# Kernel tuning notes

Hardware: AMD Instinct MI355X
Metric: run time of the kernel (lower is better)

## Reference

```python
"""Hybrid parallel-branch decoder trunk (2 layers).

Each layer: x <- x + W_o( sum_g sigmoid(gate_g(u)) * P_g(branch_g(u)) ),  u = RMSNorm(x)
            x <- x + W_down( relu(W_up RMSNorm(x))^2 )
Branches (all causal, all reading the same u through ONE combined input projection):
  A: gated short convolution  B * conv3(C * x_in)            (8 groups x 64 channels)
  B: gated linear attention (GLA), chunked, low-rank forget gate (4 heads, dk=64, dv=128)
  C: sliding-window GQA (window 128) with per-head sinks, QK-norm and partial rotary
     (8 query heads, 2 kv heads, head_dim 64)
Inputs: x (BATCH, SEQ, D_MODEL) float32, positions (BATCH, SEQ) int32, per-layer weights
stacked on a leading DEPTH axis. Output: (BATCH, SEQ, D_MODEL).
"""
import jax, jax.numpy as jnp
from jax import lax
import numpy as np

D_MODEL = 1024
BATCH = 16
SEQ = 2048
DEPTH = 2

CONV_GROUPS = 8
CONV_GROUP_DIM = 64
CONV_DIM = CONV_GROUPS * CONV_GROUP_DIM
CONV_WIDTH = 3
GLA_HEADS = 4
GLA_DK = 64
GLA_DV = 128
GLA_RANK = 16
GLA_TAU = 16.0
GLA_CHUNK = 64
SWA_HEADS = 8
SWA_KV_HEADS = 2
SWA_HEAD_DIM = 64
SWA_WINDOW = 128
SWA_BLOCK = 128
ROPE_THETA = 500000.0
ROPE_DIM = SWA_HEAD_DIM // 4
N_BRANCHES = 3
BRANCH_WIDTH = 512
D_FF = 4 * D_MODEL
NORM_EPS = 1e-6
SPLITS = (CONV_DIM, CONV_DIM, CONV_DIM,
          GLA_HEADS * GLA_DK, GLA_HEADS * GLA_DK, GLA_HEADS * GLA_DV, GLA_HEADS * GLA_DV, GLA_RANK,
          SWA_HEADS * SWA_HEAD_DIM, SWA_KV_HEADS * SWA_HEAD_DIM, SWA_KV_HEADS * SWA_HEAD_DIM,
          N_BRANCHES * D_MODEL)
N_IN = sum(SPLITS)


def rms_norm(x, w):
    x32 = x.astype(jnp.float32)
    y = x32 * lax.rsqrt(jnp.mean(x32 * x32, axis=-1, keepdims=True) + NORM_EPS)
    return (y * w.astype(jnp.float32)).astype(x.dtype)


def short_conv_mixer(cx, cb, cc, conv_w, conv_b):
    u = cc * cx
    y = lax.conv_general_dilated(
        u, conv_w[:, None, :], window_strides=(1,), padding=[(CONV_WIDTH - 1, 0)],
        dimension_numbers=('NWC', 'WIO', 'NWC'), feature_group_count=CONV_DIM)
    return cb * (y + conv_b)


def gla_mixer(q, k, v, r, a, wa2, ba, onorm_w):
    f32 = jnp.float32
    Bsz, S, _ = q.shape
    N, L = S // GLA_CHUNK, GLA_CHUNK

    def heads(t, d):
        return t.reshape(Bsz, N, L, GLA_HEADS, d).transpose(0, 3, 1, 2, 4)

    q = heads(q.astype(f32) * GLA_DK ** -0.5, GLA_DK)
    k = heads(k.astype(f32), GLA_DK)
    v = heads(v.astype(f32), GLA_DV)
    glog = jax.nn.log_sigmoid((a @ wa2 + ba).astype(f32)) / GLA_TAU
    b = jnp.cumsum(heads(glog, GLA_DK), axis=3)
    b_last = b[:, :, :, -1:, :]
    q_in = q * jnp.exp(b)
    k_in = k * jnp.exp(-b)
    k_end = k * jnp.exp(b_last - b)
    causal = jnp.tril(jnp.ones((L, L), dtype=bool))
    att = jnp.where(causal, jnp.einsum('bhnid,bhnjd->bhnij', q_in, k_in), 0.0)
    o_intra = jnp.einsum('bhnij,bhnjv->bhniv', att, v)
    chunk_kv = jnp.einsum('bhnjd,bhnjv->bhndv', k_end, v)
    chunk_decay = jnp.exp(b_last[:, :, :, 0, :])

    def step(state, inp):
        kv_n, dec_n = inp
        return dec_n[..., None] * state + kv_n, state

    init = jnp.zeros((Bsz, GLA_HEADS, GLA_DK, GLA_DV), f32)
    _, states = lax.scan(step, init, (jnp.moveaxis(chunk_kv, 2, 0), jnp.moveaxis(chunk_decay, 2, 0)))
    states = jnp.moveaxis(states, 0, 2)
    o = o_intra + jnp.einsum('bhnid,bhndv->bhniv', q_in, states)
    o = o.transpose(0, 2, 3, 1, 4).reshape(Bsz, S, GLA_HEADS, GLA_DV)
    o = rms_norm(o, onorm_w).reshape(Bsz, S, GLA_HEADS * GLA_DV)
    return (o * jax.nn.silu(r.astype(f32))).astype(r.dtype)


def rope_partial(x, cos, sin):
    half = ROPE_DIM // 2
    x1, x2, rest = x[..., :half], x[..., half:ROPE_DIM], x[..., ROPE_DIM:]
    return jnp.concatenate([x1 * cos - x2 * sin, x2 * cos + x1 * sin, rest], axis=-1)


def with_prev_block(t):
    pad = ((0, 0), (1, 0)) + ((0, 0),) * (t.ndim - 2)
    prev = jnp.pad(t, pad)[:, :-1]
    return jnp.concatenate([prev, t], axis=2)


def swa_mixer(q, k, v, positions, qn_w, kn_w, sinks):
    f32 = jnp.float32
    Bsz, S, _ = q.shape
    G = SWA_HEADS // SWA_KV_HEADS
    N, T = S // SWA_BLOCK, SWA_BLOCK
    q = rms_norm(q.reshape(Bsz, S, SWA_HEADS, SWA_HEAD_DIM).astype(f32), qn_w)
    k = rms_norm(k.reshape(Bsz, S, SWA_KV_HEADS, SWA_HEAD_DIM).astype(f32), kn_w)
    v = v.reshape(Bsz, S, SWA_KV_HEADS, SWA_HEAD_DIM).astype(f32)
    inv_freq = ROPE_THETA ** (-jnp.arange(0, ROPE_DIM, 2, dtype=f32) / ROPE_DIM)
    ang = positions.astype(f32)[..., None] * inv_freq
    cos, sin = jnp.cos(ang)[:, :, None, :], jnp.sin(ang)[:, :, None, :]
    q = rope_partial(q, cos, sin) * SWA_HEAD_DIM ** -0.5
    k = rope_partial(k, cos, sin)
    qb = q.reshape(Bsz, N, T, SWA_KV_HEADS, G, SWA_HEAD_DIM)
    kw = with_prev_block(k.reshape(Bsz, N, T, SWA_KV_HEADS, SWA_HEAD_DIM))
    vw = with_prev_block(v.reshape(Bsz, N, T, SWA_KV_HEADS, SWA_HEAD_DIM))
    s = jnp.einsum('bnqkgd,bnckd->bkgnqc', qb, kw)
    qpos = jnp.arange(N)[:, None] * T + jnp.arange(T)[None, :]
    kpos = (jnp.arange(N)[:, None] - 1) * T + jnp.arange(2 * T)[None, :]
    diff = qpos[:, :, None] - kpos[:, None, :]
    mask = (diff >= 0) & (diff < SWA_WINDOW) & (kpos[:, None, :] >= 0)
    s = jnp.where(mask, s, -jnp.inf)
    sink = sinks.astype(f32).reshape(SWA_KV_HEADS, G)[None, :, :, None, None, None]
    m = jnp.maximum(jnp.max(s, axis=-1, keepdims=True), sink)
    p = jnp.exp(s - m)
    denom = jnp.sum(p, axis=-1, keepdims=True) + jnp.exp(sink - m)
    o = jnp.einsum('bkgnqc,bnckd->bkgnqd', p, vw) / denom
    o = o.transpose(0, 3, 4, 1, 2, 5).reshape(Bsz, S, SWA_HEADS * SWA_HEAD_DIM)
    return o


def setup_inputs(seed: int = 0) -> dict:
    key = jax.random.key(seed)
    ks = jax.random.split(key, 20)
    f32 = jnp.float32
    nrm = lambda k, shape, scale: jax.random.normal(k, shape, f32) * scale
    x = jax.random.normal(ks[0], (BATCH, SEQ, D_MODEL), f32)
    positions = jnp.broadcast_to(jnp.arange(SEQ, dtype=jnp.int32)[None, :], (BATCH, SEQ))
    return {
        "x": x,
        "positions": positions,
        "norm1_w": 1.0 + nrm(ks[1], (DEPTH, D_MODEL), 0.02),
        "w_in": nrm(ks[2], (DEPTH, D_MODEL, N_IN), D_MODEL ** -0.5),
        "conv_w": nrm(ks[3], (DEPTH, CONV_WIDTH, CONV_DIM), CONV_WIDTH ** -0.5),
        "conv_b": nrm(ks[4], (DEPTH, CONV_DIM), 0.02),
        "gla_wa2": nrm(ks[5], (DEPTH, GLA_RANK, GLA_HEADS * GLA_DK), GLA_RANK ** -0.5),
        "gla_ba": nrm(ks[6], (DEPTH, GLA_HEADS * GLA_DK), 0.1),
        "gla_onorm_w": 1.0 + nrm(ks[7], (DEPTH, GLA_DV), 0.02),
        "q_norm_w": 1.0 + nrm(ks[8], (DEPTH, SWA_HEAD_DIM), 0.02),
        "k_norm_w": 1.0 + nrm(ks[9], (DEPTH, SWA_HEAD_DIM), 0.02),
        "sinks": nrm(ks[10], (DEPTH, SWA_HEADS), 0.5),
        "w_branch": nrm(ks[11], (DEPTH, N_BRANCHES, BRANCH_WIDTH, D_MODEL), BRANCH_WIDTH ** -0.5),
        "w_o": nrm(ks[12], (DEPTH, D_MODEL, D_MODEL), D_MODEL ** -0.5),
        "norm2_w": 1.0 + nrm(ks[13], (DEPTH, D_MODEL), 0.02),
        "w_up": nrm(ks[14], (DEPTH, D_MODEL, D_FF), D_MODEL ** -0.5),
        "w_down": nrm(ks[15], (DEPTH, D_FF, D_MODEL), D_FF ** -0.5),
    }


def reference(x, positions, norm1_w, w_in, conv_w, conv_b, gla_wa2, gla_ba, gla_onorm_w,
              q_norm_w, k_norm_w, sinks, w_branch, w_o, norm2_w, w_up, w_down):
    Bsz, S, D = x.shape
    split_idx = np.cumsum(SPLITS)[:-1].tolist()
    for l in range(DEPTH):
        u = rms_norm(x, norm1_w[l])
        proj = u @ w_in[l]
        (cx, cb, cc, gq, gk, gv, gr, ga, sq, sk, sv, gates) = jnp.split(proj, split_idx, axis=-1)
        ya = short_conv_mixer(cx, cb, cc, conv_w[l], conv_b[l])
        yb = gla_mixer(gq, gk, gv, gr, ga, gla_wa2[l], gla_ba[l], gla_onorm_w[l])
        yc = swa_mixer(sq, sk, sv, positions, q_norm_w[l], k_norm_w[l], sinks[l])
        ybr = jnp.stack([ya.astype(x.dtype), yb.astype(x.dtype), yc.astype(x.dtype)], axis=2)
        branch = jnp.einsum('bsgc,gcd->bsgd', ybr, w_branch[l])
        gate = jax.nn.sigmoid(gates.reshape(Bsz, S, N_BRANCHES, D))
        mixed = jnp.sum(gate * branch, axis=2)
        x = x + mixed @ w_o[l]
        h = rms_norm(x, norm2_w[l])
        x = x + jnp.square(jax.nn.relu(h @ w_up[l])) @ w_down[l]
    return x
```

## Files before the change

### kernel.hip

```cpp
#include <hip/hip_runtime.h>
#include <hip/hip_cooperative_groups.h>
#include <cstdio>
#include <cstdint>
namespace cg = cooperative_groups;

#define LAS __attribute__((address_space(3)))
typedef unsigned short bf16_t;
typedef short bf16x8 __attribute__((ext_vector_type(8)));
typedef float f32x4 __attribute__((ext_vector_type(4)));
typedef unsigned u32x4 __attribute__((ext_vector_type(4)));
typedef unsigned u32x2 __attribute__((ext_vector_type(2)));
typedef int i32x4 __attribute__((ext_vector_type(4)));
typedef int i32x8 __attribute__((ext_vector_type(8)));

constexpr int M = 32768, SEQ = 2048, D = 1024, NPROJ = 4096, NGATE = 3072, DFF = 4096, NIN = 6928, YW = 1536;
constexpr float EPS = 1e-6f;
constexpr int C_CX = 0, C_CB = 512, C_CC = 1024, C_GQ = 1536, C_GK = 1792, C_GV = 2048, C_GR = 2560, C_Z = 3072, C_SQ = 3328, C_SK = 3840, C_SV = 3968;
constexpr size_t MiB = 1u << 20;
constexpr size_t WS_SSA = 0, WS_SSB = 1 * MiB, WS_DEC = 2 * MiB, WS_WIN = 4 * MiB, WS_WG = 12 * MiB, WS_WBR = 18 * MiB, WS_WO = 21 * MiB, WS_WUP = 23 * MiB, WS_WDN = 31 * MiB;
constexpr size_t WS_XB = 40 * MiB, WS_Y = 104 * MiB, WS_S = 200 * MiB, WS_PROJ = 232 * MiB, WS_MIXED = WS_PROJ + 192 * MiB, WS_END = 496 * MiB;
constexpr int LDS_BYTES = 147456;
constexpr size_t DO_W1 = 32 * MiB, DO_AGG = 68 * MiB, DO_PC = 76 * MiB, DO_AGGD = 77 * MiB, WS_WDN1 = 488 * MiB;

typedef float f32x2_t __attribute__((ext_vector_type(2))); typedef __bf16 bf16x2_t __attribute__((ext_vector_type(2)));
// ... 55 lines not shown
    const unsigned ldsw = (unsigned)wid * 1024u;
    const int aoff = lds_byte(wr * 64 + fr, fq * 8), boff = lds_byte(wc * 32 + fr, fq * 8);
#define PG8_SA(b, h) (((b) * 2 + (h)) * HTB)
#define PG8_SB(b, h) ((4 + (b) * 2 + (h)) * HTB)
#define PG8_STAGE(bufoff, gbase, voff) do { _Pragma("unroll") for (int _i = 0; _i < 2; ++_i) \
        __builtin_amdgcn_global_load_lds((const unsigned*)((const char*)(gbase) + (voff)[_i]), (LAS unsigned*)(lds + (bufoff) + ldsw + _i * 8192), 16, 0, 0); } while (0)
#define PG8_LDA(dst, b, h) do { _Pragma("unroll") for (int m = 0; m < 4; ++m) _Pragma("unroll") for (int k = 0; k < 2; ++k) dst[m][k] = *(const LAS bf16x8*)(lds + PG8_SA(b, h) + aoff + m * 2048 + k * 1024); } while (0)
#define PG8_LDB(dst, b, h) do { _Pragma("unroll") for (int n = 0; n < 2; ++n) _Pragma("unroll") for (int k = 0; k < 2; ++k) dst[n][k] = *(const LAS bf16x8*)(lds + PG8_SB(b, h) + boff + n * 2048 + k * 1024); } while (0)
#define PG8_MMA(ai, bj, At, Bt) do { __builtin_amdgcn_s_setprio(1); _Pragma("unroll") for (int m = 0; m < 4; ++m) _Pragma("unroll") for (int n = 0; n < 2; ++n) { \
        if constexpr (FP8) { const i32x8 b8_ = __builtin_shufflevector(__builtin_bit_cast(i32x4, Bt[n][0]), __builtin_bit_cast(i32x4, Bt[n][1]), 0, 1, 2, 3, 4, 5, 6, 7); \
            const i32x8 a8_ = __builtin_shufflevector(__builtin_bit_cast(i32x4, At[m][0]), __builtin_bit_cast(i32x4, At[m][1]), 0, 1, 2, 3, 4, 5, 6, 7); \
            asm volatile("v_mfma_scale_f32_16x16x128_f8f6f4 %0, %1, %2, %0, %3, %3 op_sel_hi:[0,0,0]" : "+v"(acc[ai][bj][m][n]) : "v"(b8_), "v"(a8_), "v"(sc8_)); } \
        else { _Pragma("unroll") for (int k = 0; k < 2; ++k) acc[ai][bj][m][n] = __builtin_amdgcn_mfma_f32_16x16x32_bf16(Bt[n][k], At[m][k], acc[ai][bj][m][n], 0, 0, 0); } } \
        __builtin_amdgcn_s_setprio(0); } while (0)
#define PG8_WAIT_V(n) asm volatile("s_waitcnt vmcnt(" #n ")" ::: "memory")
#define PG8_WAIT_L(n) asm volatile("s_waitcnt lgkmcnt(" #n ")" ::: "memory")
#define PG8_BAR __builtin_amdgcn_s_barrier()
#define PG8_SCHED __builtin_amdgcn_sched_barrier(0)
    Unit cur, nxt; int ui = 0;
    if (!S.next(0, cur)) return;
    f32x4 acc[2][2][4][2];
#pragma unroll
    for (int a = 0; a < 2; ++a)
#pragma unroll
        for (int b = 0; b < 2; ++b)
#pragma unroll
            for (int m = 0; m < 4; ++m)
#pragma unroll
                for (int n = 0; n < 2; ++n) acc[a][b][m][n] = (f32x4){0.f, 0.f, 0.f, 0.f};
    bf16x8 At[4][2], B0[2][2], B1[2][2];
    const int sc8_ = 0x7f7f7f7f;
    (void)sc8_;
    const char* cA; const char* cB; S.ptrs(g, cur, cA, cB);
    u32x4 itmp[2][4][2];
    if constexpr (Epi::INIT) E.init_load(itmp, cur, wr, wc, fr, fq);
    PG8_STAGE(PG8_SB(0, 0), cB, voffB); PG8_STAGE(PG8_SB(0, 1), cB + hstepB, voffB); PG8_STAGE(PG8_SA(0, 0), cA, voffA); PG8_STAGE(PG8_SA(0, 1), cA + hstepA, voffA);
    E.table_fill(lds, S, tid);
    if (wr == 1) PG8_BAR;
    PG8_WAIT_V(2); PG8_BAR;
    PG8_STAGE(PG8_SB(1, 0), cB + kstep, voffB); PG8_STAGE(PG8_SA(1, 0), cA + kstep, voffA); PG8_STAGE(PG8_SB(1, 1), cB + hstepB + kstep, voffB);
    PG8_WAIT_V(6); PG8_BAR;
    if constexpr (Epi::INIT) E.init_apply(acc, itmp);
    for (;;) {
        const bool has_next = S.next(ui + 1, nxt);
        const char* nA = cA; const char* nB = cB; if (has_next) S.ptrs(g, nxt, nA, nB);
#pragma nounroll
        for (int t = 0; t < nt; t += 2) {
            const bool last = (t == nt - 2);
            const char* a1 = cA + (size_t)(t + 1) * kstep;
            const char* a2 = last ? nA : cA + (size_t)(t + 2) * kstep; const char* b2 = last ? nB : cB + (size_t)(t + 2) * kstep;
            const char* a3 = a2 + kstep; const char* b3 = b2 + kstep;
            PG8_LDB(B0, 0, 0); PG8_LDB(B1, 0, 1); PG8_SCHED; PG8_LDA(At, 0, 0); PG8_STAGE(PG8_SA(1, 1), a1 + hstepA, voffA);
            PG8_WAIT_V(8); PG8_WAIT_L(0); PG8_BAR; PG8_MMA(0, 0, At, B0); PG8_MMA(0, 1, At, B1); PG8_BAR; PG8_SCHED;
            PG8_LDA(At, 0, 1); PG8_STAGE(PG8_SB(0, 0), b2, voffB); PG8_STAGE(PG8_SB(0, 1), b2 + hstepB, voffB); PG8_STAGE(PG8_SA(0, 0), a2, voffA);
            PG8_WAIT_V(8); PG8_WAIT_L(0); PG8_BAR; PG8_MMA(1, 0, At, B0); PG8_MMA(1, 1, At, B1); PG8_BAR; PG8_SCHED;
            PG8_LDB(B0, 1, 0); PG8_LDB(B1, 1, 1); PG8_SCHED; PG8_LDA(At, 1, 0); PG8_STAGE(PG8_SA(0, 1), a2 + hstepA, voffA);
            PG8_WAIT_V(8); PG8_WAIT_L(0); PG8_BAR; PG8_MMA(0, 0, At, B0); PG8_MMA(0, 1, At, B1); PG8_BAR; PG8_SCHED;
            PG8_LDA(At, 1, 1); PG8_STAGE(PG8_SB(1, 0), b3, voffB); PG8_STAGE(PG8_SB(1, 1), b3 + hstepB, voffB); PG8_STAGE(PG8_SA(1, 0), a3, voffA);
            PG8_WAIT_V(8); PG8_WAIT_L(0); PG8_BAR; PG8_MMA(1, 0, At, B0); PG8_MMA(1, 1, At, B1); PG8_BAR; PG8_SCHED;
        }
        if (wr == 0) PG8_BAR;
        if constexpr (FP8) asm volatile("s_nop 15\n\ts_nop 15" ::: "memory");
        E(acc, cur, wr, wc, fr, fq, ui, lds);
        if (!has_next) break;
        if (!E.keep_acc(cur)) {
#pragma unroll
        for (int a = 0; a < 2; ++a)
#pragma unroll
            for (int b = 0; b < 2; ++b)
#pragma unroll
                for (int m = 0; m < 4; ++m)
#pragma unroll
                    for (int n = 0; n < 2; ++n) acc[a][b][m][n] = (f32x4){0.f, 0.f, 0.f, 0.f};
        }
        cur = nxt; cA = nA; cB = nB; ++ui;
        if (wr == 1) PG8_BAR;
    }
    PG8_WAIT_V(0);
    PG8_BAR;
#undef PG8_SA
#undef PG8_SB
#undef PG8_STAGE
#undef PG8_LDA
#undef PG8_LDB
#undef PG8_MMA
#undef PG8_WAIT_V
#undef PG8_WAIT_L
#undef PG8_BAR
#undef PG8_SCHED
}

__device__ __forceinline__ u32x4 pack8(const f32x4 v0, const f32x4 v1) { u32x4 w; w.x = cvt_pk_bf16(v0[0], v0[1]); w.y = cvt_pk_bf16(v0[2], v0[3]); w.z = cvt_pk_bf16(v1[0], v1[1]); w.w = cvt_pk_bf16(v1[2], v1[3]); return w; }
constexpr int RSTD_OFF = 131072 + 1024;
#define LOAD_RSTD(rs, tab, ui, wr, fr) float rs[2][4]; { const LAS float* t_ = (tab) + (ui) * 256 + (wr) * 64 + (fr); \
    _Pragma("unroll") for (int ai = 0; ai < 2; ++ai) _Pragma("unroll") for (int m = 0; m < 4; ++m) rs[ai][m] = t_[ai * HALF + m * 16]; }
template <class Sched>
__device__ __forceinline__ void rstd_table_fill(LAS unsigned char* lds, const float* ss, const Sched& S, int tid) {
    LAS float* tab = (LAS float*)(lds + RSTD_OFF);
    const int t = tid & 255, half = tid >> 8;
#pragma unroll
    for (int i = 0; i < 4; ++i) { Unit u; const int ui = i * 2 + half;
        if (S.next(ui, u)) tab[ui * 256 + t] = rsqrtf(ss[u.pm * BM + t] * (1.0f / 1024.0f) + EPS); }
    __syncthreads();
}

struct EpiProj {
    static constexpr bool PERM = true, INIT = false;
    bf16_t* O; const float* ss; const float* ba;
    __device__ __forceinline__ bool keep_acc(const Unit&) const { return false; }
    template <class Sched_> __device__ __forceinline__ void table_fill(LAS unsigned char* lds, const Sched_& S, int tid) const { rstd_table_fill(lds, ss, S, tid); }
    __device__ __forceinline__ void operator()(f32x4 (&acc)[2][2][4][2], const Unit& u, int wr, int wc, int fr, int fq, int ui, LAS unsigned char* lds) const {
        const int row0 = u.pm * BM + wr * 64 + fr, col0 = u.pn * BM + wc * 32 + 8 * fq;
        const bool isz = (u.pn == 12);
        LOAD_RSTD(rs, (const LAS float*)(lds + RSTD_OFF), ui, wr, fr)
        f32x4 bz[2][2];
#pragma unroll
        for (int bj = 0; bj < 2; ++bj)
#pragma unroll
            for (int n = 0; n < 2; ++n) bz[bj][n] = isz ? *(const f32x4*)(ba + (col0 - C_Z) + bj * HALF + 4 * n) : (f32x4){0.f, 0.f, 0.f, 0.f};
#pragma unroll
        for (int ai = 0; ai < 2; ++ai)
#pragma unroll
            for (int m = 0; m < 4; ++m) { const int row = row0 + ai * HALF + m * 16; const float r = rs[ai][m]; bf16_t* rowp = O + (size_t)row * NPROJ + col0;
#pragma unroll
                for (int bj = 0; bj < 2; ++bj) { f32x4 v0 = acc[ai][bj][m][0] * r, v1 = acc[ai][bj][m][1] * r;
                    if (isz) { v0 = v0 + bz[bj][0]; v1 = v1 + bz[bj][1];
#pragma unroll
                        for (int j = 0; j < 4; ++j) { v0[j] = glog_of(v0[j]); v1[j] = glog_of(v1[j]); } }
                    *(u32x4*)(rowp + bj * HALF) = pack8(v0, v1); } }
    }
};
struct EpiGate {
    static constexpr bool PERM = true, INIT = false;
    bf16_t* O; const float* ss; float zscale;
    __device__ __forceinline__ bool keep_acc(const Unit&) const { return false; }
    template <class Sched_> __device__ __forceinline__ void table_fill(LAS unsigned char* lds, const Sched_& S, int tid) const { rstd_table_fill(lds, ss, S, tid); }
    __device__ __forceinline__ void operator()(f32x4 (&acc)[2][2][4][2], const Unit& u, int wr, int wc, int fr, int fq, int ui, LAS unsigned char* lds) const {
        const int row0 = u.pm * BM + wr * 64 + fr, col0 = u.pn * BM + wc * 32 + 8 * fq;
        LOAD_RSTD(rs, (const LAS float*)(lds + RSTD_OFF), ui, wr, fr)
#pragma unroll
        for (int ai = 0; ai < 2; ++ai)
#pragma unroll
            for (int m = 0; m < 4; ++m) { const int row = row0 + ai * HALF + m * 16; const float r = rs[ai][m]; bf16_t* rowp = O + (size_t)row * NGATE + col0;
#pragma unroll
                for (int bj = 0; bj < 2; ++bj) { const float rz = r * zscale; f32x4 v0 = acc[ai][bj][m][0] * rz, v1 = acc[ai][bj][m][1] * rz;
#pragma unroll
                    for (int j = 0; j < 4; ++j) { v0[j] = fminf(1.f + __expf(-v0[j]), 1e30f); v1[j] = fminf(1.f + __expf(-v1[j]), 1e30f); }
                    *(u32x4*)(rowp + bj * HALF) = pack8(v0, v1); } }
    }
};
struct EpiUp {
    static constexpr bool PERM = true, INIT = false;
    bf16_t* O; const float* ss;
    __device__ __forceinline__ bool keep_acc(const Unit&) const { return false; }
    template <class Sched_> __device__ __forceinline__ void table_fill(LAS unsigned char* lds, const Sched_& S, int tid) const { rstd_table_fill(lds, ss, S, tid); }
    __device__ __forceinline__ void operator()(f32x4 (&acc)[2][2][4][2], const Unit& u, int wr, int wc, int fr, int fq, int ui, LAS unsigned char* lds) const {
        const int row0 = u.pm * BM + wr * 64 + fr, col0 = u.pn * BM + wc * 32 + 8 * fq;
        LOAD_RSTD(rs, (const LAS float*)(lds + RSTD_OFF), ui, wr, fr)
#pragma unroll
        for (int ai = 0; ai < 2; ++ai)
#pragma unroll
            for (int m = 0; m < 4; ++m) { const int row = row0 + ai * HALF + m * 16; const float r = rs[ai][m]; bf16_t* rowp = O + (size_t)row * DFF + col0;
#pragma unroll
                for (int bj = 0; bj < 2; ++bj) { f32x4 v0 = acc[ai][bj][m][0] * r, v1 = acc[ai][bj][m][1] * r;
#pragma unroll
                    for (int j = 0; j < 4; ++j) { const float a = fmaxf(v0[j], 0.f), b = fmaxf(v1[j], 0.f); v0[j] = a * a; v1[j] = b * b; }
                    *(u32x4*)(rowp + bj * HALF) = pack8(v0, v1); } }
    }
};
struct EpiBr {
    static constexpr bool PERM = true, INIT = false;
    const bf16_t* gates; bf16_t* mixed;
    __device__ __forceinline__ bool keep_acc(const Unit& u) const { return (u.pn >> 2) < 2; }
    template <class Sched_> __device__ __forceinline__ void table_fill(LAS unsigned char*, const Sched_&, int) const {}
    __device__ __forceinline__ void operator()(f32x4 (&acc)[2][2][4][2], const Unit& u, int wr, int wc, int fr, int fq, int ui, LAS unsigned char* lds) const {
        const int g = u.pn >> 2;
        const int row0 = u.pm * BM + wr * 64 + fr, col0 = (u.pn & 3) * BM + wc * 32 + 8 * fq;
        u32x4 ga[2][2][2], gb[2][2][2];
#define BR_LOAD(slot, q) do { _Pragma("unroll") for (int m2 = 0; m2 < 2; ++m2) _Pragma("unroll") for (int bj = 0; bj < 2; ++bj) { \
            const bf16_t* gp = gates + (size_t)(row0 + ((q) >> 1) * HALF + (((q) & 1) * 2 + m2) * 16) * NGATE + g * 1024 + col0 + bj * HALF; \
            ga[slot][m2][bj] = *(const u32x4*)gp; gb[slot][m2][bj] = (g < 2) ? *(const u32x4*)(gp + 1024) : (u32x4){0x3f803f80u, 0x3f803f80u, 0x3f803f80u, 0x3f803f80u}; } } while (0)
        BR_LOAD(0, 0); BR_LOAD(1, 1);
#pragma unroll
        for (int q = 0; q < 4; ++q) { const int ai = q >> 1, sl = q & 1;
#pragma unroll
            for (int m2 = 0; m2 < 2; ++m2)
#pragma unroll
                for (int bj = 0; bj < 2; ++bj) { const int m = (q & 1) * 2 + m2, row = row0 + ai * HALF + m * 16; const u32x4 a = ga[sl][m2][bj], b = gb[sl][m2][bj];
                    float f[8];
#pragma unroll
                    for (int e = 0; e < 4; ++e) { f[2 * e] = bflo(b[e]) * __builtin_amdgcn_rcpf(bflo(a[e])); f[2 * e + 1] = bfhi(b[e]) * __builtin_amdgcn_rcpf(bfhi(a[e])); }
                    f32x4 v0 = acc[ai][bj][m][0], v1 = acc[ai][bj][m][1];
                    v0[0] *= f[0]; v0[1] *= f[1]; v0[2] *= f[2]; v0[3] *= f[3]; v1[0] *= f[4]; v1[1] *= f[5]; v1[2] *= f[6]; v1[3] *= f[7];
                    if (g < 2) { acc[ai][bj][m][0] = v0; acc[ai][bj][m][1] = v1; }
                    else *(u32x4*)(mixed + (size_t)row * D + col0 + bj * HALF) = pack8(v0, v1); }
            asm volatile("" ::: "memory");
            if (q == 0) BR_LOAD(0, 2);
            if (q == 1) BR_LOAD(1, 3);
        }
#undef BR_LOAD
    }
};
struct EpiRes {
    static constexpr bool PERM = true, INIT = true;
    float* xout; bf16_t* xb; float* ss; unsigned char* xb8;
    __device__ __forceinline__ bool keep_acc(const Unit&) const { return false; }
    template <class Sched_> __device__ __forceinline__ void table_fill(LAS unsigned char*, const Sched_&, int) const {}
    __device__ __forceinline__ void init_load(u32x4 (&t)[2][4][2], const Unit& u, int wr, int wc, int fr, int fq) const {
        const int row0 = u.pm * BM + wr * 64 + fr, col0 = u.pn * BM + wc * 32 + 8 * fq;
#pragma unroll
        for (int ai = 0; ai < 2; ++ai)
#pragma unroll
            for (int m = 0; m < 4; ++m)
#pragma unroll
                for (int bj = 0; bj < 2; ++bj) t[ai][m][bj] = *(const u32x4*)(xb + (size_t)(row0 + ai * HALF + m * 16) * D + col0 + bj * HALF);
    }
    __device__ __forceinline__ void init_apply(f32x4 (&acc)[2][2][4][2], const u32x4 (&t)[2][4][2]) const {
#pragma unroll
        for (int ai = 0; ai < 2; ++ai)
#pragma unroll
            for (int m = 0; m < 4; ++m)
#pragma unroll
                for (int bj = 0; bj < 2; ++bj) { const u32x4 w = t[ai][m][bj];
                    acc[ai][bj][m][0] = (f32x4){bflo(w.x), bfhi(w.x), bflo(w.y), bfhi(w.y)}; acc[ai][bj][m][1] = (f32x4){bflo(w.z), bfhi(w.z), bflo(w.w), bfhi(w.w)}; }
    }
    __device__ __forceinline__ void operator()(f32x4 (&acc)[2][2][4][2], const Unit& u, int wr, int wc, int fr, int fq, int ui, LAS unsigned char* lds) const {
        const int row0 = u.pm * BM + wr * 64 + fr, col0 = u.pn * BM + wc * 32 + 8 * fq;
#pragma unroll
        for (int ai = 0; ai < 2; ++ai) {
            u32x4 xv[4][2];
#pragma unroll
            for (int m = 0; m < 4; ++m)
#pragma unroll
                for (int bj = 0; bj < 2; ++bj) xv[m][bj] = (ui > 0) ? *(const u32x4*)(xb + (size_t)(row0 + ai * HALF + m * 16) * D + col0 + bj * HALF) : (u32x4){0u, 0u, 0u, 0u};
#pragma unroll
            for (int m = 0; m < 4; ++m) { const int row = row0 + ai * HALF + m * 16; float sq = 0.f;
#pragma unroll
                for (int bj = 0; bj < 2; ++bj) { const size_t off = (size_t)row * D + col0 + bj * HALF; const u32x4 w = xv[m][bj];
                    f32x4 x0 = acc[ai][bj][m][0], x1 = acc[ai][bj][m][1];
                    x0[0] += bflo(w.x); x0[1] += bfhi(w.x); x0[2] += bflo(w.y); x0[3] += bfhi(w.y); x1[0] += bflo(w.z); x1[1] += bfhi(w.z); x1[2] += bflo(w.w); x1[3] += bfhi(w.w);
                    if (xout) { *(f32x4*)(xout + off) = x0; *(f32x4*)(xout + off + 4) = x1; }
                    sq += (x0[0] * x0[0] + x0[1] * x0[1]) + (x0[2] * x0[2] + x0[3] * x0[3]) + (x1[0] * x1[0] + x1[1] * x1[1]) + (x1[2] * x1[2] + x1[3] * x1[3]);
                    if (!xout) *(u32x4*)(xb + off) = pack8(x0, x1);
                    if (xb8) { u32x2 o8; o8.x = pk4_fp8(x0[0], x0[1], x0[2], x0[3]); o8.y = pk4_fp8(x1[0], x1[1], x1[2], x1[3]); *(u32x2*)(xb8 + off) = o8; } }
                sq += __shfl_xor(sq, 16); sq += __shfl_xor(sq, 32);
                if (fq == 0 && !xout) (void)__hip_atomic_fetch_add(ss + row, sq, __ATOMIC_RELAXED, __HIP_MEMORY_SCOPE_AGENT); }
            asm volatile("" ::: "memory");
        }
    }
};
}

struct Args {
    const float *x; const int* pos; const float *norm1_w, *w_in, *conv_w, *conv_b, *gla_wa2, *gla_ba, *gla_onorm_w, *q_norm_w, *k_norm_w, *sinks, *w_branch, *w_o, *norm2_w, *w_up, *w_down;
    float* out; unsigned char* ws;
};


__device__ __forceinline__ unsigned char* wptr(const Args& a, unsigned char* ws, int l, size_t off) { return l == 0 ? ws + off : (unsigned char*)a.out + DO_W1 + (off - WS_WIN); }
__device__ __forceinline__ unsigned char* wdn_ptr(unsigned char* ws, int l) { return l == 0 ? ws + WS_WDN : ws + WS_WDN1; }
template <class F>
__device__ __forceinline__ void transpose_items(F src4, int K, int N, bf16_t* WT, LAS float* scr, int gw, int NGW, int lane) {
    const int nblk = N / 32, nitems = (K / 64) * nblk;
    const int r8 = lane >> 3, c4 = lane & 7;
    for (int it = gw; it < nitems; it += NGW) {
        const int kb = it / nblk, nb = it - kb * nblk, k0 = 64 * kb, n0 = 32 * nb;
        f32x4 v[8];
// ... 60 lines not shown
    auto src = [=](int k, int n) -> f32x4 { return *(const f32x4*)(W + (size_t)k * D + n); };
    transpose_items(src, D, D, (bf16_t*)wptr(a, ws, l, WS_WO), scr, gw, NGW, lane);
}
__device__ __forceinline__ void conv_w_up(const Args& a, unsigned char* ws, LAS float* scr, int l, int gw, int NGW, int lane) {
    const float* W = a.w_up + (size_t)l * D * DFF; const float* nw = a.norm2_w + l * D;
    auto src = [=](int k, int n) -> f32x4 { return *(const f32x4*)(W + (size_t)k * DFF + n) * nw[k]; };
    transpose_items(src, D, DFF, (bf16_t*)wptr(a, ws, l, WS_WUP), scr, gw, NGW, lane);
}
__device__ __forceinline__ void conv_w_dn(const Args& a, unsigned char* ws, LAS float* scr, int l, int gw, int NGW, int lane) {
    const float* W = a.w_down + (size_t)l * DFF * D;
    auto src = [=](int k, int n) -> f32x4 { return *(const f32x4*)(W + (size_t)k * D + n); };
    transpose_items(src, DFF, D, (bf16_t*)wdn_ptr(ws, l), scr, gw, NGW, lane);
}
__device__ __forceinline__ float wave_sum(float v) {
#pragma unroll
    for (int o = 1; o < 64; o <<= 1) v += __shfl_xor(v, o);
    return v;
}

__device__ __forceinline__ void conv_phase(const Args& a, unsigned char* ws, int l, int gtid, int gsz) {
    const bf16_t* P = (const bf16_t*)(ws + WS_PROJ); bf16_t* Y = (bf16_t*)(ws + WS_Y);
    const float* cw = a.conv_w + l * 3 * 512; const float* cb = a.conv_b + l * 512;
    for (int id = gtid; id < (M / 16) * 64; id += gsz) {
        const int c = (id & 63) * 8, r0 = (id >> 6) * 16;
        float w0[8], w1[8], w2[8], bb[8], um1[8], um2[8];
#pragma unroll
        for (int j = 0; j < 8; ++j) { w0[j] = cw[c + j]; w1[j] = cw[512 + c + j]; w2[j] = cw[1024 + c + j]; bb[j] = cb[c + j]; um1[j] = 0.f; um2[j] = 0.f; }
        if ((r0 & (SEQ - 1)) != 0) {
            const u32x4 x1 = *(const u32x4*)(P + (size_t)(r0 - 1) * NPROJ + C_CX + c), c1 = *(const u32x4*)(P + (size_t)(r0 - 1) * NPROJ + C_CC + c);
            const u32x4 x2 = *(const u32x4*)(P + (size_t)(r0 - 2) * NPROJ + C_CX + c), c2 = *(const u32x4*)(P + (size_t)(r0 - 2) * NPROJ + C_CC + c);
#pragma unroll
            for (int j = 0; j < 4; ++j) { um1[2 * j] = bflo(x1[j]) * bflo(c1[j]); um1[2 * j + 1] = bfhi(x1[j]) * bfhi(c1[j]); um2[2 * j] = bflo(x2[j]) * bflo(c2[j]); um2[2 * j + 1] = bfhi(x2[j]) * bfhi(c2[j]); }
        }
#pragma unroll 4
        for (int i = 0; i < 16; ++i) { const size_t ro = (size_t)(r0 + i) * NPROJ + c;
            const u32x4 xv = *(const u32x4*)(P + ro + C_CX), bv = *(const u32x4*)(P + ro + C_CB), cv = *(const u32x4*)(P + ro + C_CC);
            float u[8], y[8];
#pragma unroll
            for (int j = 0; j < 4; ++j) { u[2 * j] = bflo(xv[j]) * bflo(cv[j]); u[2 * j + 1] = bfhi(xv[j]) * bfhi(cv[j]); }
#pragma unroll
            for (int j = 0; j < 4; ++j) {
                y[2 * j] = bflo(bv[j]) * (w0[2 * j] * um2[2 * j] + w1[2 * j] * um1[2 * j] + w2[2 * j] * u[2 * j] + bb[2 * j]);
                y[2 * j + 1] = bfhi(bv[j]) * (w0[2 * j + 1] * um2[2 * j + 1] + w1[2 * j + 1] * um1[2 * j + 1] + w2[2 * j + 1] * u[2 * j + 1] + bb[2 * j + 1]); }
            u32x4 o; o.x = cvt_pk_bf16(y[0], y[1]); o.y = cvt_pk_bf16(y[2], y[3]); o.z = cvt_pk_bf16(y[4], y[5]); o.w = cvt_pk_bf16(y[6], y[7]);
            *(u32x4*)(Y + (size_t)(r0 + i) * YW + c) = o;
#pragma unroll
            for (int j = 0; j < 8; ++j) { um2[j] = um1[j]; um1[j] = u[j]; }
        }
    }
}

constexpr int SW_KS = 0, SW_VT = 36864, SW_QS = SW_VT + 33792;
__device__ __forceinline__ void qk_row_norm_rope(float (&v)[16], const float (&nw16)[16], int part, float scale, int pos, bool dorope) {
    float ss = 0.f;
#pragma unroll
    for (int i = 0; i < 16; ++i) ss += v[i] * v[i];
    ss += __shfl_xor(ss, 1); ss += __shfl_xor(ss, 2);
    const float rs = rsqrtf(ss * (1.0f / 64.0f) + EPS) ;
#pragma unroll
    for (int i = 0; i < 16; ++i) v[i] = v[i] * rs * nw16[i];
    if (part == 0 && dorope) {
        const float p = (float)pos;
#pragma unroll
        for (int i = 0; i < 8; ++i) {
            const float invf = exp2f(-(float)i * 2.3664460711655217f);
            float rev = p * invf * 0.15915494309189535f; rev = rev - floorf(rev);
            const float sn = __builtin_amdgcn_sinf(rev), cs = __builtin_amdgcn_cosf(rev);
            const float x1 = v[i], x2 = v[i + 8];
            v[i] = x1 * cs - x2 * sn; v[i + 8] = x2 * cs + x1 * sn; }
    }
#pragma unroll
    for (int i = 0; i < 16; ++i) v[i] *= scale;
}
__device__ __forceinline__ void swa_phase(const Args& a, unsigned char* ws, LAS unsigned char* lds, int l, int bid, int G) {
    const bf16_t* P = (const bf16_t*)(ws + WS_PROJ); bf16_t* Y = (bf16_t*)(ws + WS_Y);
    int tid_ = threadIdx.x; asm volatile("" : "+v"(tid_));
    const int tid = tid_, lane = tid & 63, w = __builtin_amdgcn_readfirstlane(tid >> 6), fr = lane & 15, fq = lane >> 4;
    const float* qnw = a.q_norm_w + l * 64; const float* knw = a.k_norm_w + l * 64; const float* sinks = a.sinks + l * 8;
    LAS bf16_t* Ks = (LAS bf16_t*)(lds + SW_KS); LAS bf16_t* Vt = (LAS bf16_t*)(lds + SW_VT); LAS bf16_t* Qs = (LAS bf16_t*)(lds + SW_QS);
    float kw16[16], qw16[16];
#pragma unroll
    for (int i = 0; i < 16; ++i) { kw16[i] = knw[(tid & 3) * 16 + i]; qw16[i] = qnw[(tid & 3) * 16 + i]; }
    for (int task = bid; task < 512; task += G) {
        const int b = task >> 5, kvh = (task >> 4) & 1, qblk = task & 15;
        __syncthreads();
#pragma unroll
        for (int pass = 0; pass < 2; ++pass) {
            const int idx = pass * 512 + tid, key = idx >> 2, part = idx & 3, kpos = (qblk - 1) * 128 + key;
            float v[16]; int pos = 0;
            if (kpos >= 0) { const size_t ro = (size_t)(b * SEQ + kpos) * NPROJ + C_SK + kvh * 64 + part * 16;
                const u32x4 a0 = *(const u32x4*)(P + ro), a1 = *(const u32x4*)(P + ro + 8);
#pragma unroll
                for (int j = 0; j < 4; ++j) { v[2 * j] = bflo(a0[j]); v[2 * j + 1] = bfhi(a0[j]); v[8 + 2 * j] = bflo(a1[j]); v[8 + 2 * j + 1] = bfhi(a1[j]); }
                pos = a.pos[b * SEQ + kpos];
            } else {
#pragma unroll
                for (int i = 0; i < 16; ++i) v[i] = 0.f; }
            qk_row_norm_rope(v, kw16, part, 1.0f, pos, kpos >= 0);
            u32x4 o0, o1;
            o0.x = cvt_pk_bf16(v[0], v[1]); o0.y = cvt_pk_bf16(v[2], v[3]); o0.z = cvt_pk_bf16(v[4], v[5]); o0.w = cvt_pk_bf16(v[6], v[7]);
            o1.x = cvt_pk_bf16(v[8], v[9]); o1.y = cvt_pk_bf16(v[10], v[11]); o1.z = cvt_pk_bf16(v[12], v[13]); o1.w = cvt_pk_bf16(v[14], v[15]);
            *(LAS u32x4*)(Ks + key * 72 + part * 16) = o0; *(LAS u32x4*)(Ks + key * 72 + part * 16 + 8) = o1;
        }
#pragma unroll
        for (int pass = 0; pass < 4; ++pass) {
            const int idx = pass * 512 + tid, key = idx & 255, c8 = idx >> 8, kpos = (qblk - 1) * 128 + key;
            u32x4 vv = (u32x4){0u, 0u, 0u, 0u};
            if (kpos >= 0) vv = *(const u32x4*)(P + (size_t)(b * SEQ + kpos) * NPROJ + C_SV + kvh * 64 + c8 * 8);
#pragma unroll
            for (int j = 0; j < 4; ++j) { Vt[(c8 * 8 + 2 * j) * 264 + key] = (bf16_t)(vv[j] & 0xffffu); Vt[(c8 * 8 + 2 * j + 1) * 264 + key] = (bf16_t)(vv[j] >> 16); }
        }
        for (int g = 0; g < 4; ++g) {
            const int h = kvh * 4 + g;
            __syncthreads();
            {
                const int q = tid >> 2, part = tid & 3; const int t = qblk * 128 + q;
                const size_t ro = (size_t)(b * SEQ + t) * NPROJ + C_SQ + h * 64 + part * 16;
                const u32x4 a0 = *(const u32x4*)(P + ro), a1 = *(const u32x4*)(P + ro + 8);
                float v[16];
#pragma unroll
                for (int j = 0; j < 4; ++j) { v[2 * j] = bflo(a0[j]); v[2 * j + 1] = bfhi(a0[j]); v[8 + 2 * j] = bflo(a1[j]); v[8 + 2 * j + 1] = bfhi(a1[j]); }
                qk_row_norm_rope(v, qw16, part, 0.125f, a.pos[b * SEQ + t], true);
                u32x4 o0, o1;
                o0.x = cvt_pk_bf16(v[0], v[1]); o0.y = cvt_pk_bf16(v[2], v[3]); o0.z = cvt_pk_bf16(v[4], v[5]); o0.w = cvt_pk_bf16(v[6], v[7]);
                o1.x = cvt_pk_bf16(v[8], v[9]); o1.y = cvt_pk_bf16(v[10], v[11]); o1.z = cvt_pk_bf16(v[12], v[13]); o1.w = cvt_pk_bf16(v[14], v[15]);
                *(LAS u32x4*)(Qs + q * 72 + part * 16) = o0; *(LAS u32x4*)(Qs + q * 72 + part * 16 + 8) = o1;
            }
            __syncthreads();
            bf16x8 qf[2];
#pragma unroll
            for (int ks = 0; ks < 2; ++ks) qf[ks] = *(const LAS bf16x8*)(Qs + (16 * w + fr) * 72 + ks * 32 + fq * 8);
            f32x4 s[9];
#pragma unroll
            for (int tt = 0; tt < 9; ++tt) { s[tt] = (f32x4){0.f, 0.f, 0.f, 0.f};
#pragma unroll
                for (int ks = 0; ks < 2; ++ks) { const bf16x8 ka = *(const LAS bf16x8*)(Ks + ((w + tt) * 16 + fr) * 72 + ks * 32 + fq * 8);
                    s[tt] = __builtin_amdgcn_mfma_f32_16x16x32_bf16(ka, qf[ks], s[tt], 0, 0, 0); } }
            const float sink = sinks[h];
            const int qi = 16 * w + fr;
            float mx = -3.0e38f;
#pragma unroll
            for (int tt = 0; tt < 9; ++tt)
#pragma unroll
                for (int j = 0; j < 4; ++j) { const int c = (w + tt) * 16 + fq * 4 + j; const bool ok = (c > qi) && (c <= qi + 128) && (qblk > 0 || c >= 128);
                    s[tt][j] = ok ? s[tt][j] : -3.0e38f; mx = fmaxf(mx, s[tt][j]); }
            mx = fmaxf(mx, __shfl_xor(mx, 16)); mx = fmaxf(mx, __shfl_xor(mx, 32));
            const float mm = fmaxf(mx, sink);
            float sum = 0.f;
#pragma unroll
            for (int tt = 0; tt < 9; ++tt)
#pragma unroll
                for (int j = 0; j < 4; ++j) { const float p = (s[tt][j] > -1.0e38f) ? __expf(s[tt][j] - mm) : 0.f; s[tt][j] = p; sum += p; }
            sum += __shfl_xor(sum, 16); sum += __shfl_xor(sum, 32);
            const float inv = 1.0f / (sum + __expf(sink - mm));
            f32x4 o[4];
#pragma unroll
            for (int dt = 0; dt < 4; ++dt) o[dt] = (f32x4){0.f, 0.f, 0.f, 0.f};
#pragma unroll
            for (int kp = 0; kp < 5; ++kp) {
                const int t0 = 2 * kp, t1 = 2 * kp + 1;
                union { u32x4 u; bf16x8 h; } pb;
                pb.u.x = cvt_pk_bf16(s[t0][0], s[t0][1]); pb.u.y = cvt_pk_bf16(s[t0][2], s[t0][3]);
                if (t1 < 9) { pb.u.z = cvt_pk_bf16(s[t1 < 9 ? t1 : 0][0], s[t1 < 9 ? t1 : 0][1]); pb.u.w = cvt_pk_bf16(s[t1 < 9 ? t1 : 0][2], s[t1 < 9 ? t1 : 0][3]); } else { pb.u.z = 0u; pb.u.w = 0u; }
#pragma unroll
                for (int dt = 0; dt < 4; ++dt) {
                    union { u32x4 u; bf16x8 h; } va;
                    const u32x2 lo = *(const LAS u32x2*)(Vt + (dt * 16 + fr) * 264 + (w + t0) * 16 + fq * 4);
                    u32x2 hi = (u32x2){0u, 0u};
                    if (t1 < 9) hi = *(const LAS u32x2*)(Vt + (dt * 16 + fr) * 264 + (w + (t1 < 9 ? t1 : 0)) * 16 + fq * 4);
                    va.u.x = lo.x; va.u.y = lo.y; va.u.z = hi.x; va.u.w = hi.y;
                    o[dt] = __builtin_amdgcn_mfma_f32_16x16x32_bf16(va.h, pb.h, o[dt], 0, 0, 0); }
            }
            const size_t yo = (size_t)(b * SEQ + qblk * 128 + qi) * YW + 1024 + h * 64 + fq * 4;
#pragma unroll
            for (int dt = 0; dt < 4; ++dt) { u32x2 ov; ov.x = cvt_pk_bf16(o[dt][0] * inv, o[dt][1] * inv); ov.y = cvt_pk_bf16(o[dt][2] * inv, o[dt][3] * inv); *(u32x2*)(Y + yo + dt * 16) = ov; }
        }
    }
    __syncthreads();
}

constexpr int GL_KE = 0, GL_VT = 9216, GL_QS = GL_VT + 18432, GL_ST = GL_QS + 9216, GL_TOT = GL_ST + 18432, GL_RED = GL_TOT + 2048;
struct GlaRegs { unsigned short g[8], k[8], q[8], v[16]; u32x4 st[2]; u32x2 r[4]; f32x4 pc[2]; };
template <bool STEP3>
__device__ __forceinline__ void gla_load(GlaRegs& R, const bf16_t* P, const bf16_t* ST, const float* PC, int c, int seg, int d, int tid, int w, int fr, int fq) {
    const int bh = c >> 5, n = c & 31, b = bh >> 2, h = bh & 3, row0 = b * SEQ + n * 64;
#pragma unroll
    for (int i = 0; i < 8; ++i) { const size_t ro = (size_t)(row0 + seg * 8 + i) * NPROJ + h * 64 + d;
        R.g[i] = P[ro + C_Z]; R.k[i] = P[ro + C_GK]; if (STEP3) R.q[i] = P[ro + C_GQ]; }
#pragma unroll
    for (int half = 0; half < 2; ++half)
#pragma unroll
        for (int i = 0; i < 8; ++i) R.v[half * 8 + i] = P[(size_t)(row0 + seg * 8 + i) * NPROJ + C_GV + h * 128 + half * 64 + d];
    if (STEP3) {
#pragma unroll
        for (int j = 0; j < 2; ++j) { const int idx = j * 512 + tid, v = idx >> 3, c8 = idx & 7; R.st[j] = *(const u32x4*)(ST + ((size_t)c * 128 + v) * 64 + c8 * 8); }
        R.pc[0] = *(const f32x4*)(PC + (size_t)c * 64 + (tid & 7) * 8); R.pc[1] = *(const f32x4*)(PC + (size_t)c * 64 + (tid & 7) * 8 + 4);
        const int it = w >> 1, vh = w & 1, row = row0 + it * 16 + fr;
#pragma unroll
        for (int x = 0; x < 4; ++x) R.r[x] = *(const u32x2*)(P + (size_t)row * NPROJ + C_GR + h * 128 + (vh * 4 + x) * 16 + fq * 4);
    }
}
__device__ __forceinline__ void gla_cumsum(const GlaRegs& R, LAS float* tot, int seg, int d, float (&bv)[8], float& blast) {
#pragma unroll
    for (int i = 0; i < 8; ++i) bv[i] = bf2f(R.g[i]);
#pragma unroll
    for (int i = 1; i < 8; ++i) bv[i] += bv[i - 1];
    tot[seg * 64 + d] = bv[7];
    __syncthreads();
    float off = 0.f, all = 0.f;
#pragma unroll
    for (int s = 0; s < 8; ++s) { const float t = tot[s * 64 + d]; all += t; off += (s < seg) ? t : 0.f; }
#pragma unroll
    for (int i = 0; i < 8; ++i) bv[i] += off;
// ... 357 lines not shown
```

Baseline: 2.606 ms.

## Double-buffer SWA query staging, batch conv row loads, drop GEMM INIT path

The sliding-window attention phase now double-buffers the normalized, rotated query tile in LDS. The next head's Q is loaded and staged while the current head finishes, which removes one block barrier per head. The short-conv loop issues eight rows of x/B/C loads up front before computing, to expose more memory-level parallelism. The residual GEMM no longer preloads the residual into the accumulators before the K loop; it always adds it in the epilogue, which cuts register pressure in the main loop. The second Q buffer assumes LDS space exists past the original Qs region, and the batched loads raise register use.

```diff
diff --git a/kernel.hip b/kernel.hip
--- a/kernel.hip
+++ b/kernel.hip
@@ -111,15 +111,12 @@
     const int sc8_ = 0x7f7f7f7f;
     (void)sc8_;
     const char* cA; const char* cB; S.ptrs(g, cur, cA, cB);
-    u32x4 itmp[2][4][2];
-    if constexpr (Epi::INIT) E.init_load(itmp, cur, wr, wc, fr, fq);
     PG8_STAGE(PG8_SB(0, 0), cB, voffB); PG8_STAGE(PG8_SB(0, 1), cB + hstepB, voffB); PG8_STAGE(PG8_SA(0, 0), cA, voffA); PG8_STAGE(PG8_SA(0, 1), cA + hstepA, voffA);
     E.table_fill(lds, S, tid);
     if (wr == 1) PG8_BAR;
     PG8_WAIT_V(2); PG8_BAR;
     PG8_STAGE(PG8_SB(1, 0), cB + kstep, voffB); PG8_STAGE(PG8_SA(1, 0), cA + kstep, voffA); PG8_STAGE(PG8_SB(1, 1), cB + hstepB + kstep, voffB);
     PG8_WAIT_V(6); PG8_BAR;
-    if constexpr (Epi::INIT) E.init_apply(acc, itmp);
     for (;;) {
         const bool has_next = S.next(ui + 1, nxt);
         const char* nA = cA; const char* nB = cB; if (has_next) S.ptrs(g, nxt, nA, nB);
@@ -184,7 +181,7 @@
 }
 
 struct EpiProj {
-    static constexpr bool PERM = true, INIT = false;
+    static constexpr bool PERM = true;
     bf16_t* O; const float* ss; const float* ba;
     __device__ __forceinline__ bool keep_acc(const Unit&) const { return false; }
     template <class Sched_> __device__ __forceinline__ void table_fill(LAS unsigned char* lds, const Sched_& S, int tid) const { rstd_table_fill(lds, ss, S, tid); }
@@ -210,7 +207,7 @@
     }
 };
 struct EpiGate {
-    static constexpr bool PERM = true, INIT = false;
+    static constexpr bool PERM = true;
     bf16_t* O; const float* ss; float zscale;
     __device__ __forceinline__ bool keep_acc(const Unit&) const { return false; }
     template <class Sched_> __device__ __forceinline__ void table_fill(LAS unsigned char* lds, const Sched_& S, int tid) const { rstd_table_fill(lds, ss, S, tid); }
@@ -229,7 +226,7 @@
     }
 };
 struct EpiUp {
-    static constexpr bool PERM = true, INIT = false;
+    static constexpr bool PERM = true;
     bf16_t* O; const float* ss;
     __device__ __forceinline__ bool keep_acc(const Unit&) const { return false; }
     template <class Sched_> __device__ __forceinline__ void table_fill(LAS unsigned char* lds, const Sched_& S, int tid) const { rstd_table_fill(lds, ss, S, tid); }
@@ -248,7 +245,7 @@
     }
 };
 struct EpiBr {
-    static constexpr bool PERM = true, INIT = false;
+    static constexpr bool PERM = true;
     const bf16_t* gates; bf16_t* mixed;
     __device__ __forceinline__ bool keep_acc(const Unit& u) const { return (u.pn >> 2) < 2; }
     template <class Sched_> __device__ __forceinline__ void table_fill(LAS unsigned char*, const Sched_&, int) const {}
@@ -281,28 +278,10 @@
     }
 };
 struct EpiRes {
-    static constexpr bool PERM = true, INIT = true;
+    static constexpr bool PERM = true;
     float* xout; bf16_t* xb; float* ss; unsigned char* xb8;
     __device__ __forceinline__ bool keep_acc(const Unit&) const { return false; }
     template <class Sched_> __device__ __forceinline__ void table_fill(LAS unsigned char*, const Sched_&, int) const {}
-    __device__ __forceinline__ void init_load(u32x4 (&t)[2][4][2], const Unit& u, int wr, int wc, int fr, int fq) const {
-        const int row0 = u.pm * BM + wr * 64 + fr, col0 = u.pn * BM + wc * 32 + 8 * fq;
-#pragma unroll
-        for (int ai = 0; ai < 2; ++ai)
-#pragma unroll
-            for (int m = 0; m < 4; ++m)
-#pragma unroll
-                for (int bj = 0; bj < 2; ++bj) t[ai][m][bj] = *(const u32x4*)(xb + (size_t)(row0 + ai * HALF + m * 16) * D + col0 + bj * HALF);
-    }
-    __device__ __forceinline__ void init_apply(f32x4 (&acc)[2][2][4][2], const u32x4 (&t)[2][4][2]) const {
-#pragma unroll
-        for (int ai = 0; ai < 2; ++ai)
-#pragma unroll
-            for (int m = 0; m < 4; ++m)
-#pragma unroll
-                for (int bj = 0; bj < 2; ++bj) { const u32x4 w = t[ai][m][bj];
-                    acc[ai][bj][m][0] = (f32x4){bflo(w.x), bfhi(w.x), bflo(w.y), bfhi(w.y)}; acc[ai][bj][m][1] = (f32x4){bflo(w.z), bfhi(w.z), bflo(w.w), bfhi(w.w)}; }
-    }
     __device__ __forceinline__ void operator()(f32x4 (&acc)[2][2][4][2], const Unit& u, int wr, int wc, int fr, int fq, int ui, LAS unsigned char* lds) const {
         const int row0 = u.pm * BM + wr * 64 + fr, col0 = u.pn * BM + wc * 32 + 8 * fq;
 #pragma unroll
@@ -311,7 +290,7 @@
 #pragma unroll
             for (int m = 0; m < 4; ++m)
 #pragma unroll
-                for (int bj = 0; bj < 2; ++bj) xv[m][bj] = (ui > 0) ? *(const u32x4*)(xb + (size_t)(row0 + ai * HALF + m * 16) * D + col0 + bj * HALF) : (u32x4){0u, 0u, 0u, 0u};
+                for (int bj = 0; bj < 2; ++bj) xv[m][bj] = *(const u32x4*)(xb + (size_t)(row0 + ai * HALF + m * 16) * D + col0 + bj * HALF);
 #pragma unroll
             for (int m = 0; m < 4; ++m) { const int row = row0 + ai * HALF + m * 16; float sq = 0.f;
 #pragma unroll
@@ -438,20 +417,25 @@
 #pragma unroll
             for (int j = 0; j < 4; ++j) { um1[2 * j] = bflo(x1[j]) * bflo(c1[j]); um1[2 * j + 1] = bfhi(x1[j]) * bfhi(c1[j]); um2[2 * j] = bflo(x2[j]) * bflo(c2[j]); um2[2 * j + 1] = bfhi(x2[j]) * bfhi(c2[j]); }
         }
-#pragma unroll 4
-        for (int i = 0; i < 16; ++i) { const size_t ro = (size_t)(r0 + i) * NPROJ + c;
-            const u32x4 xv = *(const u32x4*)(P + ro + C_CX), bv = *(const u32x4*)(P + ro + C_CB), cv = *(const u32x4*)(P + ro + C_CC);
-            float u[8], y[8];
-#pragma unroll
-            for (int j = 0; j < 4; ++j) { u[2 * j] = bflo(xv[j]) * bflo(cv[j]); u[2 * j + 1] = bfhi(xv[j]) * bfhi(cv[j]); }
-#pragma unroll
-            for (int j = 0; j < 4; ++j) {
-                y[2 * j] = bflo(bv[j]) * (w0[2 * j] * um2[2 * j] + w1[2 * j] * um1[2 * j] + w2[2 * j] * u[2 * j] + bb[2 * j]);
-                y[2 * j + 1] = bfhi(bv[j]) * (w0[2 * j + 1] * um2[2 * j + 1] + w1[2 * j + 1] * um1[2 * j + 1] + w2[2 * j + 1] * u[2 * j + 1] + bb[2 * j + 1]); }
-            u32x4 o; o.x = cvt_pk_bf16(y[0], y[1]); o.y = cvt_pk_bf16(y[2], y[3]); o.z = cvt_pk_bf16(y[4], y[5]); o.w = cvt_pk_bf16(y[6], y[7]);
-            *(u32x4*)(Y + (size_t)(r0 + i) * YW + c) = o;
-#pragma unroll
-            for (int j = 0; j < 8; ++j) { um2[j] = um1[j]; um1[j] = u[j]; }
+#pragma unroll
+        for (int hb = 0; hb < 2; ++hb) {
+            u32x4 xa[8], ba[8], ca[8];
+#pragma unroll
+            for (int i = 0; i < 8; ++i) { const size_t ro = (size_t)(r0 + hb * 8 + i) * NPROJ + c; xa[i] = *(const u32x4*)(P + ro + C_CX); ba[i] = *(const u32x4*)(P + ro + C_CB); ca[i] = *(const u32x4*)(P + ro + C_CC); }
+#pragma unroll
+            for (int i = 0; i < 8; ++i) { const u32x4 xv = xa[i], bv = ba[i], cv = ca[i];
+                float u[8], y[8];
+#pragma unroll
+                for (int j = 0; j < 4; ++j) { u[2 * j] = bflo(xv[j]) * bflo(cv[j]); u[2 * j + 1] = bfhi(xv[j]) * bfhi(cv[j]); }
+#pragma unroll
+                for (int j = 0; j < 4; ++j) {
+                    y[2 * j] = bflo(bv[j]) * (w0[2 * j] * um2[2 * j] + w1[2 * j] * um1[2 * j] + w2[2 * j] * u[2 * j] + bb[2 * j]);
+                    y[2 * j + 1] = bfhi(bv[j]) * (w0[2 * j + 1] * um2[2 * j + 1] + w1[2 * j + 1] * um1[2 * j + 1] + w2[2 * j + 1] * u[2 * j + 1] + bb[2 * j + 1]); }
+                u32x4 o; o.x = cvt_pk_bf16(y[0], y[1]); o.y = cvt_pk_bf16(y[2], y[3]); o.z = cvt_pk_bf16(y[4], y[5]); o.w = cvt_pk_bf16(y[6], y[7]);
+                *(u32x4*)(Y + (size_t)(r0 + hb * 8 + i) * YW + c) = o;
+#pragma unroll
+                for (int j = 0; j < 8; ++j) { um2[j] = um1[j]; um1[j] = u[j]; }
+            }
         }
     }
 }
@@ -478,6 +462,14 @@
 #pragma unroll
     for (int i = 0; i < 16; ++i) v[i] *= scale;
 }
+#define SWA_QLOAD(gg) do { const int q_ = tid >> 2, part_ = tid & 3, t_ = qblk * 128 + q_; const size_t ro_ = (size_t)(b * SEQ + t_) * NPROJ + C_SQ + (kvh * 4 + (gg)) * 64 + part_ * 16; \
+        qa0 = *(const u32x4*)(P + ro_); qa1 = *(const u32x4*)(P + ro_ + 8); qpos = a.pos[b * SEQ + t_]; } while (0)
+#define SWA_QSTAGE(dst) do { const int q_ = tid >> 2, part_ = tid & 3; float v_[16]; \
+        _Pragma("unroll") for (int j_ = 0; j_ < 4; ++j_) { v_[2 * j_] = bflo(qa0[j_]); v_[2 * j_ + 1] = bfhi(qa0[j_]); v_[8 + 2 * j_] = bflo(qa1[j_]); v_[8 + 2 * j_ + 1] = bfhi(qa1[j_]); } \
+        qk_row_norm_rope(v_, qw16, part_, 0.125f, qpos, true); u32x4 o0_, o1_; \
+        o0_.x = cvt_pk_bf16(v_[0], v_[1]); o0_.y = cvt_pk_bf16(v_[2], v_[3]); o0_.z = cvt_pk_bf16(v_[4], v_[5]); o0_.w = cvt_pk_bf16(v_[6], v_[7]); \
+        o1_.x = cvt_pk_bf16(v_[8], v_[9]); o1_.y = cvt_pk_bf16(v_[10], v_[11]); o1_.z = cvt_pk_bf16(v_[12], v_[13]); o1_.w = cvt_pk_bf16(v_[14], v_[15]); \
+        *(LAS u32x4*)((dst) + q_ * 72 + part_ * 16) = o0_; *(LAS u32x4*)((dst) + q_ * 72 + part_ * 16 + 8) = o1_; } while (0)
 __device__ __forceinline__ void swa_phase(const Args& a, unsigned char* ws, LAS unsigned char* lds, int l, int bid, int G) {
     const bf16_t* P = (const bf16_t*)(ws + WS_PROJ); bf16_t* Y = (bf16_t*)(ws + WS_Y);
     int tid_ = threadIdx.x; asm volatile("" : "+v"(tid_));
@@ -516,26 +508,15 @@
 #pragma unroll
             for (int j = 0; j < 4; ++j) { Vt[(c8 * 8 + 2 * j) * 264 + key] = (bf16_t)(vv[j] & 0xffffu); Vt[(c8 * 8 + 2 * j + 1) * 264 + key] = (bf16_t)(vv[j] >> 16); }
         }
+        u32x4 qa0, qa1; int qpos;
+        SWA_QLOAD(0); SWA_QSTAGE(Qs); SWA_QLOAD(1);
         for (int g = 0; g < 4; ++g) {
+            LAS bf16_t* Qg = Qs + (g & 1) * (128 * 72);
             const int h = kvh * 4 + g;
             __syncthreads();
-            {
-                const int q = tid >> 2, part = tid & 3; const int t = qblk * 128 + q;
-                const size_t ro = (size_t)(b * SEQ + t) * NPROJ + C_SQ + h * 64 + part * 16;
-                const u32x4 a0 = *(const u32x4*)(P + ro), a1 = *(const u32x4*)(P + ro + 8);
-                float v[16];
-#pragma unroll
-                for (int j = 0; j < 4; ++j) { v[2 * j] = bflo(a0[j]); v[2 * j + 1] = bfhi(a0[j]); v[8 + 2 * j] = bflo(a1[j]); v[8 + 2 * j + 1] = bfhi(a1[j]); }
-                qk_row_norm_rope(v, qw16, part, 0.125f, a.pos[b * SEQ + t], true);
-                u32x4 o0, o1;
-                o0.x = cvt_pk_bf16(v[0], v[1]); o0.y = cvt_pk_bf16(v[2], v[3]); o0.z = cvt_pk_bf16(v[4], v[5]); o0.w = cvt_pk_bf16(v[6], v[7]);
-                o1.x = cvt_pk_bf16(v[8], v[9]); o1.y = cvt_pk_bf16(v[10], v[11]); o1.z = cvt_pk_bf16(v[12], v[13]); o1.w = cvt_pk_bf16(v[14], v[15]);
-                *(LAS u32x4*)(Qs + q * 72 + part * 16) = o0; *(LAS u32x4*)(Qs + q * 72 + part * 16 + 8) = o1;
-            }
-            __syncthreads();
             bf16x8 qf[2];
 #pragma unroll
-            for (int ks = 0; ks < 2; ++ks) qf[ks] = *(const LAS bf16x8*)(Qs + (16 * w + fr) * 72 + ks * 32 + fq * 8);
+            for (int ks = 0; ks < 2; ++ks) qf[ks] = *(const LAS bf16x8*)(Qg + (16 * w + fr) * 72 + ks * 32 + fq * 8);
             f32x4 s[9];
 #pragma unroll
             for (int tt = 0; tt < 9; ++tt) { s[tt] = (f32x4){0.f, 0.f, 0.f, 0.f};
@@ -580,11 +561,14 @@
             const size_t yo = (size_t)(b * SEQ + qblk * 128 + qi) * YW + 1024 + h * 64 + fq * 4;
 #pragma unroll
             for (int dt = 0; dt < 4; ++dt) { u32x2 ov; ov.x = cvt_pk_bf16(o[dt][0] * inv, o[dt][1] * inv); ov.y = cvt_pk_bf16(o[dt][2] * inv, o[dt][3] * inv); *(u32x2*)(Y + yo + dt * 16) = ov; }
+            if (g < 3) { SWA_QSTAGE(Qs + ((g + 1) & 1) * (128 * 72)); if (g < 2) SWA_QLOAD(g + 2); }
         }
     }
     __syncthreads();
 }
 
+#undef SWA_QLOAD
+#undef SWA_QSTAGE
 constexpr int GL_KE = 0, GL_VT = 9216, GL_QS = GL_VT + 18432, GL_ST = GL_QS + 9216, GL_TOT = GL_ST + 18432, GL_RED = GL_TOT + 2048;
 struct GlaRegs { unsigned short g[8], k[8], q[8], v[16]; u32x4 st[2]; u32x2 r[4]; f32x4 pc[2]; };
 template <bool STEP3>
```

New measurement: 2.567 ms. About the same (-1.5%).
